# Optimization experiments

Hardware: AMD Instinct MI355X
Metric: run time of the kernel (lower is better)

## Reference

```python
import math
import jax, jax.numpy as jnp
from jax import lax
import numpy as np

D_MODEL = 2048
BATCH = 4
SEQ = 4096
DEPTH = 2

NSA_HEADS = 16
NSA_KV_GROUPS = 4
NSA_HEAD_DIM = 64
NSA_CMP_LEN = 32
NSA_CMP_STRIDE = 16
NSA_CMP_HIDDEN = 256
NSA_SEL_LEN = 64
NSA_SEL_BLOCKS = 16
NSA_WINDOW = 512
DSA_HEADS = 16
DSA_HEAD_DIM = 64
DSA_KV_LATENT = 256
IDX_HEADS = 16
IDX_DIM = 32
DSA_TOPK_MAX = 256
INDEX_SCALE = (IDX_HEADS * IDX_DIM) ** -0.5
D_FF = 5632
REL_BUCKETS = 32
REL_MAX_DIST = 128
TOTAL_HEADS = NSA_HEADS + DSA_HEADS
Q_BLOCK = 128
N_SUBLAYERS = 3
ADA_INIT = 0.5
RMS_EPS = 1e-6
NEG_INF = -1e30
FORCE_BONUS = 1e4

NSA_KV_WIDTH = NSA_KV_GROUPS * NSA_HEAD_DIM
IN_SPLITS = (
    NSA_HEADS * NSA_HEAD_DIM,
    NSA_KV_WIDTH, NSA_KV_WIDTH,
    NSA_KV_WIDTH, NSA_KV_WIDTH,
    NSA_KV_WIDTH, NSA_KV_WIDTH,
    NSA_HEADS * 3,
    DSA_HEADS * DSA_HEAD_DIM,
    DSA_KV_LATENT,
    IDX_HEADS * IDX_DIM,
    IDX_DIM,
    IDX_HEADS,
    2 * D_MODEL,
)
N_IN = sum(IN_SPLITS)


def _rmsnorm(x, g):
    xf = x.astype(jnp.float32)
    y = xf * lax.rsqrt(jnp.mean(xf * xf, axis=-1, keepdims=True) + RMS_EPS)
    return (y * g.astype(jnp.float32)).astype(x.dtype)


def _masked_softmax(s, mask):
    s = jnp.where(mask, s.astype(jnp.float32), NEG_INF)
    m = jnp.max(s, axis=-1, keepdims=True)
    p = jnp.where(mask, jnp.exp(s - m), 0.0)
    return p / jnp.maximum(jnp.sum(p, axis=-1, keepdims=True), 1e-30)


def _t5_bucket(dist):
    n = jnp.maximum(dist, 0)
    exact = REL_BUCKETS // 2
    nf = jnp.maximum(n, 1).astype(jnp.float32)
    large = exact + (jnp.log(nf / exact) / math.log(REL_MAX_DIST / exact)
                     * (REL_BUCKETS - exact)).astype(jnp.int32)
    large = jnp.minimum(large, REL_BUCKETS - 1)
    return jnp.where(n < exact, n, large)


def _to_blocks(a):
    b, s = a.shape[:2]
    return jnp.moveaxis(a.reshape(b, s // Q_BLOCK, Q_BLOCK, *a.shape[2:]), 1, 0)


def _from_blocks(o):
    nq, b, qb, f = o.shape
    return jnp.moveaxis(o, 0, 1).reshape(b, nq * qb, f)


def _swiglu(h, w_i, w_o):
    g, u = jnp.split(h @ w_i, 2, axis=-1)
    return (jax.nn.silu(g) * u) @ w_o


def _modulate(x, g, m):
    return _rmsnorm(x, g) * (1.0 + m[:, 1][:, None, :]) + m[:, 0][:, None, :]


def _nsa(q, kc, vc, ks, vs, kw, vw, gates, pe_k, pe_v, wk1, wk2, wv1, wv2, rel_bias):
    B, S = q.shape[:2]
    H, G, DK = NSA_HEADS, NSA_KV_GROUPS, NSA_HEAD_DIM
    HG = H // G
    scale = DK ** -0.5
    f32 = jnp.float32

    n_cmp = (S - NSA_CMP_LEN) // NSA_CMP_STRIDE + 1
    cmp_start = (np.arange(n_cmp) * NSA_CMP_STRIDE).astype(np.int32)
    blk_idx = cmp_start[:, None] + np.arange(NSA_CMP_LEN, dtype=np.int32)[None, :]
    cmp_end = jnp.asarray(cmp_start + NSA_CMP_LEN - 1)

    def compress(t, pe, w1, w2):
        blocks = jnp.moveaxis(t[:, blk_idx], 3, 2) + pe
        flat = blocks.reshape(B, n_cmp, G, NSA_CMP_LEN * DK)
        return jax.nn.silu(flat @ w1) @ w2

    k_cmp = compress(kc, pe_k, wk1, wk2)
    v_cmp = compress(vc, pe_v, wv1, wv2)

    n_blk = S // NSA_SEL_LEN
    n_sel = min(NSA_SEL_BLOCKS, n_blk)
    sel_start = np.arange(n_blk) * NSA_SEL_LEN
    overlap = jnp.asarray(((cmp_start[:, None] < sel_start[None, :] + NSA_SEL_LEN)
                           & (cmp_start[:, None] + NSA_CMP_LEN > sel_start[None, :])).astype(np.float32))
    k_sb = ks.reshape(B, n_blk, NSA_SEL_LEN, G, DK).transpose(0, 3, 1, 2, 4)
    v_sb = vs.reshape(B, n_blk, NSA_SEL_LEN, G, DK).transpose(0, 3, 1, 2, 4)

    pad = ((0, 0), (NSA_WINDOW, 0), (0, 0), (0, 0))
    kw_pad = jnp.pad(kw, pad)
    vw_pad = jnp.pad(vw, pad)
    table_n = rel_bias[:, :H]
    table_g = table_n.reshape(REL_BUCKETS, G, HG)
    wq = jnp.arange(Q_BLOCK)
    wk = jnp.arange(Q_BLOCK + NSA_WINDOW)
    off_w = wq[:, None] - wk[None, :] + NSA_WINDOW
    bias_w = table_n[_t5_bucket(off_w)].reshape(Q_BLOCK, Q_BLOCK + NSA_WINDOW, G, HG).transpose(0, 2, 3, 1)
    mask_w_rel = (off_w >= 0) & (off_w < NSA_WINDOW)
    bidx = jnp.arange(B)[:, None, None, None]
    gidx = jnp.arange(G)[None, None, :, None]
    blk = jnp.arange(n_blk)

    def block(args):
        i, qb, gb = args
        t = i * Q_BLOCK + wq
        qg = qb.reshape(B, Q_BLOCK, G, HG, DK)
        gg = gb.reshape(B, Q_BLOCK, G, HG, 3)

        dist_c = t[:, None] - cmp_end[None, :]
        bias_c = table_n[_t5_bucket(dist_c)].reshape(Q_BLOCK, n_cmp, G, HG).transpose(0, 2, 3, 1)
        s_c = jnp.einsum('btghd,bngd->btghn', qg, k_cmp).astype(f32) * scale + bias_c
        p_c = _masked_softmax(s_c, (dist_c >= 0)[:, None, None, :])
        o_c = jnp.einsum('btghn,bngd->btghd', p_c.astype(v_cmp.dtype), v_cmp)

        imp = jnp.einsum('btghn,nj->btgj', p_c, overlap)
        cur = t // NSA_SEL_LEN
        forced = (blk[None, :] == 0) | (blk[None, :] == cur[:, None]) | (blk[None, :] == cur[:, None] - 1)
        visible = blk[None, :] * NSA_SEL_LEN <= t[:, None]
        imp = jnp.where(visible[None, :, None, :],
                        imp + jnp.where(forced, FORCE_BONUS, 0.0)[None, :, None, :], NEG_INF)
        _, sel = lax.top_k(imp, n_sel)
        n_tok = n_sel * NSA_SEL_LEN
        k_g = k_sb[bidx, gidx, sel].reshape(B, Q_BLOCK, G, n_tok, DK)
        v_g = v_sb[bidx, gidx, sel].reshape(B, Q_BLOCK, G, n_tok, DK)
        pos = (sel[..., None] * NSA_SEL_LEN + jnp.arange(NSA_SEL_LEN)).reshape(B, Q_BLOCK, G, n_tok)
        dist_s = t[None, :, None, None] - pos
        bias_s = jnp.moveaxis(table_g[_t5_bucket(dist_s), gidx], -1, 3)
        s_s = jnp.einsum('btghd,btgkd->btghk', qg, k_g).astype(f32) * scale + bias_s
        p_s = _masked_softmax(s_s, (dist_s >= 0)[:, :, :, None, :])
        o_s = jnp.einsum('btghk,btgkd->btghd', p_s.astype(v_g.dtype), v_g)

        k_wb = lax.dynamic_slice_in_dim(kw_pad, i * Q_BLOCK, Q_BLOCK + NSA_WINDOW, axis=1)
        v_wb = lax.dynamic_slice_in_dim(vw_pad, i * Q_BLOCK, Q_BLOCK + NSA_WINDOW, axis=1)
        mask_w = mask_w_rel & ((i * Q_BLOCK - NSA_WINDOW + wk) >= 0)[None, :]
        s_w = jnp.einsum('btghd,bsgd->btghs', qg, k_wb).astype(f32) * scale + bias_w
        p_w = _masked_softmax(s_w, mask_w[:, None, None, :])
        o_w = jnp.einsum('btghs,bsgd->btghd', p_w.astype(v_wb.dtype), v_wb)

        o = gg[..., 0:1] * o_c + gg[..., 1:2] * o_s + gg[..., 2:3] * o_w
        return o.reshape(B, Q_BLOCK, H * DK)

    nq = S // Q_BLOCK
    out = lax.map(block, (jnp.arange(nq), _to_blocks(q), _to_blocks(gates)))
    return _from_blocks(out)


def _dsa(q, ckv, qi, ki, wi, w_uk, w_uv, rel_bias):
    B, S = q.shape[:2]
    k_top = min(DSA_TOPK_MAX, S // 4)
    scale = DSA_HEAD_DIM ** -0.5
    table_d = rel_bias[:, NSA_HEADS:]
    bidx = jnp.arange(B)[:, None, None]
    s_pos = jnp.arange(S)

    def block(args):
        i, qb, qib, wib = args
        t = i * Q_BLOCK + jnp.arange(Q_BLOCK)
        idx_logits = jnp.einsum('bthe,bse->bths', qib, ki)
        score = jnp.einsum('bths,bth->bts', jax.nn.relu(idx_logits), wib).astype(jnp.float32)
        score = jnp.where(s_pos[None, None, :] <= t[None, :, None], score, NEG_INF)
        _, idx = lax.top_k(score, k_top)
        c_g = ckv[bidx, idx]
        q_lat = jnp.einsum('bthd,chd->bthc', qb, w_uk)
        dist = t[None, :, None] - idx
        bias = jnp.moveaxis(table_d[_t5_bucket(dist)], -1, 2)
        s = jnp.einsum('bthc,btkc->bthk', q_lat, c_g).astype(jnp.float32) * scale + bias
        p = _masked_softmax(s, (dist >= 0)[:, :, None, :])
        o_lat = jnp.einsum('bthk,btkc->bthc', p.astype(c_g.dtype), c_g)
        o = jnp.einsum('bthc,chd->bthd', o_lat, w_uv)
        return o.reshape(B, Q_BLOCK, DSA_HEADS * DSA_HEAD_DIM)

    nq = S // Q_BLOCK
    out = lax.map(block, (jnp.arange(nq), _to_blocks(q), _to_blocks(qi), _to_blocks(wi)))
    return _from_blocks(out)


def _mixer(h, w_in, pe_k, pe_v, wk1, wk2, wv1, wv2, g_kv, w_uk, w_uv,
           w_up_nsa, w_up_dsa, w_out, rel_bias):
    B, S, D = h.shape
    cuts = [int(v) for v in np.cumsum(IN_SPLITS)[:-1]]
    (q_n, kc, vc, ks, vs, kw, vw, g_n, q_d, ckv, qi, ki, wi, a_m) = jnp.split(h @ w_in, cuts, axis=-1)
    kv_shape = (B, S, NSA_KV_GROUPS, NSA_HEAD_DIM)
    o_n = _nsa(q_n.reshape(B, S, NSA_HEADS, NSA_HEAD_DIM),
               kc.reshape(kv_shape), vc.reshape(kv_shape),
               ks.reshape(kv_shape), vs.reshape(kv_shape),
               kw.reshape(kv_shape), vw.reshape(kv_shape),
               jax.nn.sigmoid(g_n).reshape(B, S, NSA_HEADS, 3),
               pe_k, pe_v, wk1, wk2, wv1, wv2, rel_bias)
    o_d = _dsa(q_d.reshape(B, S, DSA_HEADS, DSA_HEAD_DIM),
               _rmsnorm(ckv, g_kv),
               qi.reshape(B, S, IDX_HEADS, IDX_DIM), ki, wi * INDEX_SCALE,
               w_uk, w_uv, rel_bias)
    a_m = jax.nn.sigmoid(a_m).reshape(B, S, 2, D)
    y = a_m[:, :, 0] * (o_n @ w_up_nsa) + a_m[:, :, 1] * (o_d @ w_up_dsa)
    return y @ w_out


def setup_inputs(seed: int = 0) -> dict:
    key = jax.random.key(seed)
    k = jax.random.split(key, 24)
    f32 = jnp.float32
    D = D_MODEL

    def nrm(kk, shape, s):
        return jax.random.normal(kk, shape, f32) * s

    cmp_in = NSA_CMP_LEN * NSA_HEAD_DIM
    return {
        "x": nrm(k[0], (BATCH, SEQ, D), 1.0),
        "c": nrm(k[1], (BATCH, D), 1.0),
# ... rest of the reference not shown
```

## Files before the change

### kernel.hip

```cpp
#include <hip/hip_runtime.h>
#include <cstdio>
#include <cstdint>


#ifndef PHM
#define PHM 0xffff
#endif
#define PHON(k) (((PHM) >> (k)) & 1)
#ifndef REP_P0
#define REP_P0 1
#endif
#ifndef REP_FFI
#define REP_FFI 1
#endif
#ifndef REP_FFO
#define REP_FFO 1
#endif
#ifndef REP_WIN
#define REP_WIN 1
#endif
#ifndef REP_UP
#define REP_UP 1
#endif
#ifndef REP_MOD
// ... 209 lines not shown
constexpr size_t WS_CMPH = WS_OLAT + (size_t)M * 4096 * 2;
constexpr size_t WS_KCMP = WS_CMPH + (size_t)2 * 4096 * 256 * 2;
constexpr size_t WS_ON = WS_KCMP + (size_t)2 * 16 * 256 * 64 * 2;
constexpr size_t WS_OD = WS_ON + SZ_QN;
constexpr size_t WS_WC1 = WS_OD + SZ_QN;
constexpr size_t WS_WC2 = WS_WC1 + (size_t)DEPTH * 512 * 2048 * 2;
constexpr size_t WS_B1 = WS_WC2 + (size_t)DEPTH * 2 * 64 * 256 * 2;
constexpr size_t WS_WUK = WS_B1 + 4096;
constexpr size_t WS_WUVT = WS_WUK + (size_t)DEPTH * 256 * 1024 * 2;
constexpr size_t WS_END = WS_WUVT + (size_t)DEPTH * 1024 * 256 * 2;
constexpr size_t WS_YT = WS_ACT;
constexpr size_t WS_Y = WS_H;
constexpr float QSCALE = 0.125f * 1.4426950408889634f, LOG2E = 1.4426950408889634f, INDEX_SCALE = 0.04419417382415922f;

constexpr int CW_TMO = 0, CW_CODE = 1;
constexpr int CW_BAR = 4096;

constexpr int RING_OFF = 0, RING_BYTES = 131072;
constexpr int LDSCTL_OFF = RING_BYTES, MISC_OFF = LDSCTL_OFF + 320;
constexpr int EXTRA_OFF = 132096;
constexpr int LDS_BYTES = 163840;

#define GAS __attribute__((address_space(1)))
#define LAS __attribute__((address_space(3)))
typedef unsigned short bf16;
typedef unsigned v4u __attribute__((ext_vector_type(4)));
typedef float f32x4 __attribute__((ext_vector_type(4)));
typedef short bf16x8 __attribute__((ext_vector_type(8)));
typedef GAS unsigned gu32;
#define RLX_AGENT __ATOMIC_RELAXED, __HIP_MEMORY_SCOPE_AGENT
#define LDS_WAIT() asm volatile("s_waitcnt lgkmcnt(0)" ::: "memory")
#define VM_WAIT() asm volatile("s_waitcnt vmcnt(0)" ::: "memory")
__device__ __forceinline__ unsigned f2bf(float f) { unsigned u = __builtin_bit_cast(unsigned, f); return (u + 0x7fffu + ((u >> 16) & 1u)) >> 16; }
__device__ __forceinline__ unsigned pk2(float lo, float hi) { return pg8::cvt_pk_bf16(lo, hi); }
typedef __bf16 hbf2 __attribute__((ext_vector_type(2)));
typedef float hf2 __attribute__((ext_vector_type(2)));
__device__ __forceinline__ unsigned cvtpk(float lo, float hi) { const hf2 v = {lo, hi}; return __builtin_bit_cast(unsigned, __builtin_convertvector(v, hbf2)); }
template <class T> __device__ __forceinline__ T* launder(T* p) { asm volatile("" : "+s"(p)); return p; }

#define XB_TMO      128
#define XB_XCNT(j)  (256  + 64 * (j))
#define XB_XSUB(j)  (1280 + 64 * (j))
#define XB_XGEN(j)  (2304 + 64 * (j))
#define XB_TOP      3328
#define XB_TOPGEN   3392
#define XCD_BAR_WORDS 3456
#define XB_SPIN_CAP (1u << 25)

__device__ __forceinline__ unsigned xb_ld(unsigned* p)              { return __hip_atomic_load(p, __ATOMIC_RELAXED, __HIP_MEMORY_SCOPE_AGENT); }
__device__ __forceinline__ unsigned xb_add(unsigned* p, unsigned v) { return __hip_atomic_fetch_add(p, v, __ATOMIC_RELAXED, __HIP_MEMORY_SCOPE_AGENT); }
__device__ __forceinline__ unsigned xb_xcc_id() { return (unsigned)__builtin_amdgcn_s_getreg((3 << 11) | 20) & 0xFu; }
#define XB_SPIN(cond, bar) do { unsigned _sp = 0; while (cond) { __builtin_amdgcn_s_sleep(1); \
    if ((++_sp & 255u) == 0u) { if (xb_ld(&(bar)[XB_TMO])) break; if (_sp > XB_SPIN_CAP) { atomicAdd(&(bar)[XB_TMO], 1u); break; } } } } while (0)

struct XcdBarrier { unsigned* bar; unsigned x; volatile LAS unsigned* st; };

__device__ __forceinline__ XcdBarrier xcd_barrier_post(unsigned* bar, volatile LAS unsigned* st) {
    XcdBarrier b; b.bar = bar; b.x = xb_xcc_id(); b.st = st;
    if (threadIdx.x == 0) (void)xb_add(&bar[XB_XCNT(b.x)], 1u);
    return b;
}
__device__ __forceinline__ void xcd_barrier_complete(unsigned* bar, unsigned x, unsigned& nloc, unsigned& nx) {
    const unsigned G = gridDim.x * gridDim.y * gridDim.z;
    unsigned sum, cnt, mine, sp = 0u;
    for (;;) {
        sum = 0u; cnt = 0u; mine = 0u;
#pragma unroll
// ... 59 lines not shown
    v += __builtin_amdgcn_update_dpp(0, v, 0x4E, 0xf, 0xf, true);
    v += __builtin_amdgcn_update_dpp(0, v, 0x141, 0xf, 0xf, true);
    v += __builtin_amdgcn_update_dpp(0, v, 0x140, 0xf, 0xf, true);
    return (__builtin_amdgcn_readlane(v, 0) + __builtin_amdgcn_readlane(v, 16)) + (__builtin_amdgcn_readlane(v, 32) + __builtin_amdgcn_readlane(v, 48));
}
__device__ __forceinline__ float wave_sum(float v) {
    v += swz<1>(v); v += swz<2>(v); v += swz<4>(v); v += swz<8>(v); v += swz<16>(v);
    return xsum32(v);
}
__device__ __forceinline__ float silu_f(float g) { return g * __builtin_amdgcn_rcpf(1.0f + __builtin_amdgcn_exp2f(-1.4426950408889634f * g)); }
__device__ __forceinline__ float sigmoid_f(float g) { return __builtin_amdgcn_rcpf(1.0f + __builtin_amdgcn_exp2f(-1.4426950408889634f * g)); }

struct MapIdent { __device__ __forceinline__ int operator()(int n) const { return n; } };
struct MapFfnIn {
    __device__ __forceinline__ int operator()(int n) const { const int isu = n >= FF, c = isu ? n - FF : n; return (c >> 7) * 256 + isu * 128 + (c & 127); } };
struct MapWin {
    __device__ __forceinline__ int operator()(int n) const { return n < 2560 ? n : (n < 2608 ? n + 1840 : (n < 4448 ? n - 48 : n + 160)); } };
template <class Map>
__device__ __forceinline__ void p0_transpose_item(const float* W, int K, int N, bf16* WT, const Map& mp, LAS float* scr, int item, int lane, int ldk = 0, int koff = 0) {
    if (ldk == 0) ldk = K;
    const int nblk = N / 32, kb = item / nblk, nb = item % nblk, k0 = 64 * kb, n0 = 32 * nb;
    float tv[32];
    { const GAS float* wp = (const GAS float*)(W + (size_t)(k0 + (lane >> 5)) * N + n0 + (lane & 31));
#pragma unroll
      for (int i = 0; i < 32; ++i) tv[i] = wp[(size_t)(2 * i) * N]; }
#pragma unroll
    for (int i = 0; i < 32; ++i) scr[(2 * i + (lane >> 5)) * 33 + (lane & 31)] = tv[i];
    LDS_WAIT(); asm volatile("" ::: "memory");
    const int c = lane & 7;
#pragma unroll
    for (int j = 0; j < 4; ++j) { const int n = (lane >> 3) + 8 * j; const LAS float* s = scr + (8 * c) * 33 + n;
        v4u o; o.x = pk2(s[0 * 33], s[1 * 33]); o.y = pk2(s[2 * 33], s[3 * 33]); o.z = pk2(s[4 * 33], s[5 * 33]); o.w = pk2(s[6 * 33], s[7 * 33]);
        *(GAS v4u*)(WT + (size_t)mp(n0 + n) * ldk + koff + k0 + 8 * c) = o; }
    LDS_WAIT(); asm volatile("" ::: "memory");
}

struct Args { const float* in[22]; float* out; unsigned char* ws; int ph_lo, ph_hi, li, pad; };

struct EpiSwiglu {
    static constexpr bool PERM = true; static constexpr bool HAS_MID = false;
    bf16* O;
    __device__ __forceinline__ void operator()(const pg8::f32x4 (&acc)[2][2][4][2], const pg8::Unit& u, int wr, int wc, int fr, int fq) const {
        const int row0 = u.pm * 256 + wr * 64 + fr, col0 = u.pn * 128 + wc * 32 + 8 * fq;
        bf16* base = O + (size_t)row0 * FF + col0;
#pragma unroll
        for (int ai = 0; ai < 2; ++ai)
#pragma unroll
            for (int m = 0; m < 4; ++m) {
                pg8::u32x4 w;
                { const pg8::f32x4 g = acc[ai][0][m][0], uu = acc[ai][1][m][0];
                  w.x = pg8::cvt_pk_bf16(silu_f(g[0]) * uu[0], silu_f(g[1]) * uu[1]); w.y = pg8::cvt_pk_bf16(silu_f(g[2]) * uu[2], silu_f(g[3]) * uu[3]); }
                { const pg8::f32x4 g = acc[ai][0][m][1], uu = acc[ai][1][m][1];
                  w.z = pg8::cvt_pk_bf16(silu_f(g[0]) * uu[0], silu_f(g[1]) * uu[1]); w.w = pg8::cvt_pk_bf16(silu_f(g[2]) * uu[2], silu_f(g[3]) * uu[3]); }
                *(pg8::u32x4*)(base + (size_t)(ai * 128 + m * 16) * FF) = w;
                asm volatile("" ::: "memory");
            }
    }
};
struct EpiResid {
    static constexpr bool PERM = false; static constexpr bool HAS_MID = false;
    const float* xin; float* xout; const float* gate;
    float coef;
    __device__ __forceinline__ void operator()(const pg8::f32x4 (&acc)[2][2][4][2], const pg8::Unit& u, int wr, int wc, int fr, int fq) const {
        const int b = u.pm >> 4;
        const int row0 = u.pm * 256 + wr * 64 + fr, col0 = u.pn * 256 + wc * 32 + 4 * fq;
        pg8::f32x4 gv[2][2];
// ... 657 lines not shown
            int base = 0, eqb = 0;
#pragma unroll
            for (int g4 = 0; g4 < 16; ++g4) {
                if (4 * g4 <= cmax) {
#pragma unroll
                    for (int c = 4 * g4; c < 4 * g4 + 4; ++c) {
                        const bool eq = sc[c] == thr; const u64 meq = __ballot(eq);
                        const bool sel = (sc[c] > thr) || (eq && (eqb + mbcnt64(meq) < need));
                        const u64 ms = __ballot(sel);
                        if (sel) idxl[base + mbcnt64(ms)] = (unsigned short)(64 * c + lane);
                        base += __builtin_popcountll(ms); eqb += __builtin_popcountll(meq);
                    }
                }
            }
            }
#undef DSA_COUNT_L
#undef DSA_COUNT
        }
    }
    for (int rep_a = 0; rep_a < REP_DSA_ATT; ++rep_a) {
    bf16x8 qf[8];
    { const bf16* qp = QLAT + row * 4096 + fr * 256 + 8 * fq;
#pragma unroll
      for (int ks = 0; ks < 8; ++ks) qf[ks] = *(const GAS bf16x8*)(qp + 32 * ks); }
    f32x4 o[16];
#pragma unroll
    for (int ct = 0; ct < 16; ++ct) o[ct] = (f32x4){0.f, 0.f, 0.f, 0.f};
    float m = -1e30f, l = 0.f;
    const int nhc = (nsel + 15) >> 4;
    const GAS char* Cbase = (const GAS char*)(CKVN + (size_t)b * SEQ * 256) + fq * 16;
    bf16x8 crA[8], crB[8];
#define DSA_LOADT(cr, hc) do { const GAS char* src_ = Cbase + (size_t)idxl[16 * (hc) + fr] * 512; \
        _Pragma("unroll") for (int ks = 0; ks < 8; ++ks) cr[ks] = *(const GAS bf16x8*)(src_ + ks * 64); } while (0)
#define DSA_PV(pb_, rbase) do { \
        _Pragma("unroll") for (int cb = 0; cb < 2; ++cb) { s16x4 tf_[8];                      \
            _Pragma("unroll") for (int c8 = 0; c8 < 8; ++c8) tf_[c8] = __builtin_bit_cast(s16x4, __builtin_amdgcn_ds_read_tr16_b64_v4i16((LAS s16x4*)((rbase) + (8 * cb + c8) * 512))); \
            __builtin_amdgcn_sched_barrier(0); \
            _Pragma("unroll") for (int c8 = 0; c8 < 8; ++c8) o[8 * cb + c8] = __builtin_amdgcn_mfma_f32_16x16x16bf16_1k(tf_[c8], pb_, o[8 * cb + c8], 0, 0, 0); \
            __builtin_amdgcn_sched_barrier(0); } \
    } while (0)
#define DSA_PAIR(hc) do { \
        const bool two_ = (hc) + 1 < nhc; \
        const s16x4 iaA = *(LAS const s16x4*)(idxl + 16 * (hc) + 4 * fq), iaB = *(LAS const s16x4*)(idxl + 16 * (hc) + 16 + 4 * fq); \
        f32x4 s0 = {0.f, 0.f, 0.f, 0.f}, s1 = {0.f, 0.f, 0.f, 0.f}; \
        _Pragma("unroll") for (int ks = 0; ks < 8; ++ks) s0 = MFMA16(crA[ks], qf[ks], s0); \
        if (two_) { _Pragma("unroll") for (int ks = 0; ks < 8; ++ks) s1 = MFMA16(crB[ks], qf[ks], s1); } \
        _Pragma("unroll") for (int ks = 0; ks < 8; ++ks) *(LAS bf16x8*)(Cb + (4 * ks + fq) * 256 + fr * 16) = crA[ks]; \
        if (two_) { _Pragma("unroll") for (int ks = 0; ks < 8; ++ks) *(LAS bf16x8*)(Cb + 8192 + (4 * ks + fq) * 256 + fr * 16) = crB[ks]; } \
        if ((hc) + 2 < nhc) DSA_LOADT(crA, (hc) + 2); \
        if ((hc) + 3 < nhc) DSA_LOADT(crB, (hc) + 3); \
        float sv[8], bz[8]; \
        _Pragma("unroll") for (int r = 0; r < 4; ++r) { bz[r] = lut[min(max(t - (int)(unsigned short)iaA[r], 0), 127)]; bz[4 + r] = lut[min(max(t - (int)(unsigned short)iaB[r], 0), 127)]; } \
        _Pragma("unroll") for (int r = 0; r < 4; ++r) { const float va_ = s0[r] * QSCALE + bz[r], vb_ = s1[r] * QSCALE + bz[4 + r]; \
            sv[r] = (16 * (hc) + 4 * fq + r < nsel) ? va_ : -INFINITY; sv[4 + r] = (16 * (hc) + 16 + 4 * fq + r < nsel) ? vb_ : -INFINITY; } \
        float mx = fmaxf(fmaxf(fmaxf(sv[0], sv[1]), fmaxf(sv[2], sv[3])), fmaxf(fmaxf(sv[4], sv[5]), fmaxf(sv[6], sv[7]))); \
        mx = xmax16(mx); mx = xmax32(mx); \
        const float mn = fmaxf(m, mx), alpha = __builtin_amdgcn_exp2f(m - mn); m = mn; \
        float sum = 0.f; \
        _Pragma("unroll") for (int r = 0; r < 8; ++r) { sv[r] = __builtin_amdgcn_exp2f(sv[r] - mn); sum += sv[r]; } \
        l = l * alpha + sum; \
        if (__any(alpha != 1.0f)) { _Pragma("unroll") for (int ct = 0; ct < 16; ++ct) o[ct] = o[ct] * alpha; } \
        pg8::u32x2 pwA, pwB; pwA.x = cvtpk(sv[0], sv[1]); pwA.y = cvtpk(sv[2], sv[3]); pwB.x = cvtpk(sv[4], sv[5]); pwB.y = cvtpk(sv[6], sv[7]); \
        const s16x4 pbA = __builtin_bit_cast(s16x4, pwA), pbB = __builtin_bit_cast(s16x4, pwB); \
        DSA_PV(pbA, rb); \
        if (two_) DSA_PV(pbB, rb + 8192); \
    } while (0)
    LAS const unsigned char* rb = Cb + ((fr & 3) >> 1) * 256 + (4 * fq + (fr >> 2)) * 16 + (fr & 1) * 8;
    DSA_LOADT(crA, 0); if (nhc > 1) DSA_LOADT(crB, 1);
    for (int hc = 0; hc < nhc; hc += 2) DSA_PAIR(hc);
#undef DSA_PAIR
#undef DSA_PV
#undef DSA_LOADT
    const float lt = xsum16(l); const float ltt = xsum32(lt); const float inv = ltt > 0.f ? 1.0f / ltt : 0.f;
    asm volatile("s_waitcnt lgkmcnt(0)" ::: "memory");
    bf16* op = OLAT + row * 4096 + fr * 256 + 4 * fq;
#pragma unroll
    for (int ct = 0; ct < 16; ++ct) *(GAS unsigned long long*)(op + 16 * ct) = (unsigned long long)pk2(o[ct][0] * inv, o[ct][1] * inv) | ((unsigned long long)pk2(o[ct][2] * inv, o[ct][3] * inv) << 32);
    }
}

__device__ __forceinline__ void p0_prologue(Frame& F, const Args& a) {
    unsigned char* ws = a.ws;
    {
        LAS float* cact = (LAS float*)(F.lds + RING_OFF);
        LAS float* red = (LAS float*)(F.lds + RING_OFF + 32768);
        const float* c = a.in[1];
        for (int i = F.tid; i < NB * D; i += NWAVES * 64) cact[i] = silu_f(c[i]);
        __syncthreads();
        float* MOD = (float*)(ws + WS_MOD);
        const int cg = F.tid & 7, kg = F.tid >> 3;
        constexpr int NIT = DEPTH * (NMOD / 32);
        for (int it = F.vcu; it < NIT; it += F.G) {
            const int l = it / (NMOD / 32), j0 = (it % (NMOD / 32)) * 32;
            const float* W = a.in[2] + (size_t)l * D * NMOD + j0 + 4 * cg;
            f32x4 acc[4] = {{0.f, 0.f, 0.f, 0.f}, {0.f, 0.f, 0.f, 0.f}, {0.f, 0.f, 0.f, 0.f}, {0.f, 0.f, 0.f, 0.f}};
#pragma unroll 16
            for (int kk = 0; kk < 32; ++kk) { const int k = kg * 32 + kk; const f32x4 w = *(const GAS f32x4*)(W + (size_t)k * NMOD);
#pragma unroll
                for (int b = 0; b < 4; ++b) acc[b] += w * cact[b * D + k]; }
#pragma unroll
            for (int b = 0; b < 4; ++b) *(LAS f32x4*)(red + (kg * 4 + b) * 32 + 4 * cg) = acc[b];
            __syncthreads();
            if (F.tid < 128) { const int b = F.tid >> 5, col = F.tid & 31; float sm = 0.f;
#pragma unroll 16
              for (int q = 0; q < 64; ++q) sm += red[(q * 4 + b) * 32 + col];
              MOD[((size_t)l * NB + b) * NMOD + j0 + col] = sm + a.in[3][(size_t)l * NMOD + j0 + col]; }
            __syncthreads();
        }
    }
    LAS float* scr = (LAS float*)(F.lds + RING_OFF + F.wave * 16384);
    const int gw = F.vcu * NWAVES + F.wave, NGW = F.G * NWAVES;
    constexpr int I_FI = (D / 64) * (2 * FF / 32), I_FO = (FF / 64) * (D / 32), I_WIN = (D / 64) * (NIN / 32), I_UP = (1024 / 64) * (D / 32), I_WO = (D / 64) * (D / 32);
    constexpr int PER_L = 2 * I_FI + 2 * I_FO + I_WIN + 2 * I_UP + I_WO;
    for (int it = gw; it < DEPTH * PER_L; it += NGW) {
        const int l = it / PER_L; int r = it % PER_L;
        if (r < 2 * I_FI) { const int f = r / I_FI; p0_transpose_item(a.in[5] + ((size_t)l * 2 + f) * D * 2 * FF, D, 2 * FF, (bf16*)(ws + WS_WFI + ((size_t)l * 2 + f) * SZ_WFI1), MapFfnIn(), scr, r % I_FI, F.lane); continue; } r -= 2 * I_FI;
        if (r < 2 * I_FO) { const int f = r / I_FO; p0_transpose_item(a.in[6] + ((size_t)l * 2 + f) * FF * D, FF, D, (bf16*)(ws + WS_WFO + ((size_t)l * 2 + f) * SZ_WFO1), MapIdent(), scr, r % I_FO, F.lane); continue; } r -= 2 * I_FO;
        if (r < I_WIN) { p0_transpose_item(a.in[7] + (size_t)l * D * NIN, D, NIN, (bf16*)(ws + WS_WIN + (size_t)l * SZ_WIN1), MapWin(), scr, r, F.lane); continue; } r -= I_WIN;
        if (r < I_UP) { p0_transpose_item(a.in[17] + (size_t)l * 1024 * D, 1024, D, (bf16*)(ws + WS_WUPN + (size_t)l * 2 * SZ_WUP1), MapIdent(), scr, r, F.lane, 2048, 0); continue; } r -= I_UP;
        if (r < I_UP) { p0_transpose_item(a.in[18] + (size_t)l * 1024 * D, 1024, D, (bf16*)(ws + WS_WUPN + (size_t)l * 2 * SZ_WUP1), MapIdent(), scr, r, F.lane, 2048, 1024); continue; } r -= I_UP;
        p0_transpose_item(a.in[19] + (size_t)l * D * D, D, D, (bf16*)(ws + WS_WOUT + (size_t)l * SZ_WOUT1), MapIdent(), scr, r, F.lane);
    }
    for (int l = 0; l < DEPTH; ++l) { GAS v4u* p = (GAS v4u*)(ws + WS_WIN + (size_t)l * SZ_WIN1 + (size_t)4448 * D * 2);
        for (int i = gw * 64 + F.lane; i < 160 * D * 2 / 16; i += NGW * 64) p[i] = (v4u){0u, 0u, 0u, 0u}; }
    { constexpr int I_C1 = (2048 / 64) * (256 / 32), I_C2 = (256 / 64) * (64 / 32), I_UV = (256 / 64) * (1024 / 32), PER = 2 * I_C1 + 2 * I_C2 + I_UV;
      for (int it = gw; it < DEPTH * PER; it += NGW) { const int l = it / PER; int r = it % PER;
        if (r < 2 * I_C1) { const int kv = r / I_C1; p0_transpose_item(a.in[kv ? 12 : 10] + (size_t)l * 2048 * 256, 2048, 256, (bf16*)(ws + WS_WC1) + ((size_t)l * 512 + kv * 256) * 2048, MapIdent(), scr, r % I_C1, F.lane); continue; } r -= 2 * I_C1;
        if (r < 2 * I_C2) { const int kv = r / I_C2; p0_transpose_item(a.in[kv ? 13 : 11] + (size_t)l * 256 * 64, 256, 64, (bf16*)(ws + WS_WC2) + ((size_t)l * 2 + kv) * 64 * 256, MapIdent(), scr, r % I_C2, F.lane); continue; } r -= 2 * I_C2;
        p0_transpose_item(a.in[16] + (size_t)l * 256 * 1024, 256, 1024, (bf16*)(ws + WS_WUVT) + (size_t)l * 1024 * 256, MapIdent(), scr, r, F.lane); } }
    { const float* src = a.in[15]; bf16* dst = (bf16*)(ws + WS_WUK);
      for (int i = gw * 64 + F.lane; i < DEPTH * 256 * 1024 / 4; i += NGW * 64) { const f32x4 v = *(const GAS f32x4*)(src + 4 * (size_t)i);
          *(GAS unsigned long long*)(dst + 4 * (size_t)i) = (unsigned long long)pk2(v.x, v.y) | ((unsigned long long)pk2(v.z, v.w) << 32); } }
    for (int it = gw; it < DEPTH * 2 * 4; it += NGW) { const int l = it >> 3, kv = (it >> 2) & 1, j = (it & 3) * 64 + F.lane;
        const float* pe = a.in[kv ? 9 : 8] + (size_t)l * 2048; const float* w1 = a.in[kv ? 12 : 10] + (size_t)l * 2048 * 256 + j; float s = 0.f;
        for (int k = 0; k < 2048; ++k) s += pe[k] * w1[(size_t)k * 256];
        ((float*)(ws + WS_B1))[(l * 2 + kv) * 256 + j] = s; }
}

__global__ void __launch_bounds__(NWAVES * 64, 2) mk_fwd(Args args) {
    extern __shared__ __attribute__((aligned(16))) unsigned char lds[];
    Frame F;
    F.lds = (LAS unsigned char*)lds;
    F.MISC = (volatile LAS unsigned*)(F.lds + MISC_OFF);
    F.tid = threadIdx.x; F.lane = F.tid & 63; F.wave = __builtin_amdgcn_readfirstlane(F.tid >> 6);
    F.G = gridDim.x; { const int bx = blockIdx.x; F.vcu = (F.G % 8 == 0) ? (bx % 8) * (F.G / 8) + bx / 8 : bx; }
    unsigned char* ws = args.ws;
    F.ctl = (gu32*)(ws + WS_CTL);
    for (int u = F.tid; u < (LDS_BYTES - LDSCTL_OFF) / 4; u += NWAVES * 64) ((LAS unsigned*)(F.lds + LDSCTL_OFF))[u] = 0u;
    __syncthreads();
    XcdBarrier bar = xcd_barrier_post((unsigned*)(F.ctl + CW_BAR) + args.li * XCD_BAR_WORDS, F.MISC + 8);
    const int lo = args.ph_lo, hi = args.ph_hi;
#define IN(k) (lo <= (k) && (k) < hi)
#define SEAM(k) do { if ((k) + 1 < hi) xcd_barrier(bar, F.wave); } while (0)

    if (IN(0)) { for (int rep = 0; rep < REP_P0; ++rep) { p0_prologue(F, args); if (rep + 1 < REP_P0) __syncthreads(); } SEAM(0); }

    for (int ll = 0; ll < DEPTH * REP_ALL; ++ll) { const int l = ll % DEPTH;
        const int pb = 1 + l * NPL;
        if (PHON(0) && IN(pb + 0)) { unsigned char* w = launder(ws); Frame Fp = refresh(F); const float* xin0 = (l == 0) ? launder(args.in[0]) : (const float*)(w + WS_X);
            for (int rep = 0; rep < REP_MOD; ++rep) modulate_phase(Fp, xin0, (bf16*)(w + WS_H), launder(args.in[4]) + (size_t)l * 3 * D, (const float*)(w + WS_MOD) + (size_t)l * NB * NMOD); SEAM(pb + 0); }
        if (PHON(1) && IN(pb + 1)) { unsigned char* w = launder(ws); Frame Fp = refresh(F);
            pg8::Gemm g{(const bf16*)(w + WS_H), (const bf16*)(w + WS_WFI + ((size_t)l * 2 + 0) * SZ_WFI1), M, 2 * FF, D, D, D}; pg8::StaticOrder S; S.init(M, 2 * FF, Fp.G, (int)blockIdx.x);
            EpiSwiglu E{(bf16*)(w + WS_ACT)};
            for (int rep = 0; rep < REP_FFI; ++rep) pg8::gemm_phase<EpiSwiglu, pg8::StaticOrder, true, true>(Fp.lds + RING_OFF, g, S, E, Fp.wave);
            SEAM(pb + 1);
        }
        if (PHON(2) && IN(pb + 2)) { unsigned char* w = launder(ws); Frame Fp = refresh(F); const float* xin0 = (l == 0) ? launder(args.in[0]) : (const float*)(w + WS_X);
            pg8::Gemm g{(const bf16*)(w + WS_ACT), (const bf16*)(w + WS_WFO + ((size_t)l * 2 + 0) * SZ_WFO1), M, D, FF, FF, FF}; pg8::StaticOrder S; S.init(M, D, Fp.G, (int)blockIdx.x);
            EpiResid E{xin0, (float*)(w + WS_X), (const float*)(w + WS_MOD) + (size_t)l * NB * NMOD + 2 * D, 0.5f};
            for (int rep = 0; rep < (l == 0 ? REP_FFO : 1); ++rep) pg8::gemm_phase<EpiResid, pg8::StaticOrder, true, true>(Fp.lds + RING_OFF, g, S, E, Fp.wave);
            SEAM(pb + 2);
        }
        if (PHON(3) && IN(pb + 3)) { unsigned char* w = launder(ws); Frame Fp = refresh(F);
            for (int rep = 0; rep < REP_MOD; ++rep) modulate_phase(Fp, (const float*)(w + WS_X), (bf16*)(w + WS_H), launder(args.in[4]) + (size_t)l * 3 * D + D, (const float*)(w + WS_MOD) + (size_t)l * NB * NMOD + 3 * D); SEAM(pb + 3); }
        if (PHON(4) && IN(pb + 4)) { unsigned char* w = launder(ws); Frame Fp = refresh(F);
            pg8::Gemm g{(const bf16*)(w + WS_H), (const bf16*)(w + WS_WIN + (size_t)l * SZ_WIN1), M, NINP, D, D, D}; pg8::StaticOrder S; S.init(M, NINP, Fp.G, (int)blockIdx.x);
            EpiWin E{w};
            for (int rep = 0; rep < REP_WIN; ++rep) pg8::gemm_phase<EpiWin, pg8::StaticOrder, true, true>(Fp.lds + RING_OFF, g, S, E, Fp.wave);
            SEAM(pb + 4);
        }
        if (PHON(5) && IN(pb + 5)) { unsigned char* w = launder(ws); Frame Fp = refresh(F);
            const int ncmp = Fp.G > 64 ? 32 : 0;
            const bool spread = (Fp.G == 256);
            const bool iscmp = ncmp == 0 || (spread ? (Fp.vcu & 31) < 4 : Fp.vcu < ncmp);
            const int crank = spread ? (Fp.vcu >> 5) * 4 + (Fp.vcu & 31) : Fp.vcu;
            const int trank = spread ? (Fp.vcu >> 5) * 28 + (Fp.vcu & 31) - 4 : Fp.vcu - ncmp;
            if (iscmp) {
                pg8::Gemm g{(const bf16*)(w + WS_KV), (const bf16*)(w + WS_WC1 + (size_t)l * 512 * 2048 * 2), 8192, 512, 2048, 1024, 2048}; CmpOrder S{ncmp ? ncmp : Fp.G, ncmp ? crank : Fp.vcu};
                EpiCmp1 E{(bf16*)(w + WS_CMPH), (const float*)(w + WS_B1) + l * 512};
                pg8::gemm_phase<EpiCmp1, CmpOrder, true, true>(Fp.lds + RING_OFF, g, S, E, Fp.wave);
                if (ncmp) cmp2_items((const bf16*)(w + WS_CMPH), (const bf16*)(w + WS_WC2) + (size_t)l * 2 * 64 * 256, (bf16*)(w + WS_KCMP), crank * 16, crank * 16 + 16, Fp.wave, NWAVES, Fp.lane);
            }
            if (ncmp == 0 || !iscmp) { const int tr_ = ncmp ? trank : Fp.vcu; const int w0 = tr_ * NWAVES + Fp.wave, nw = (Fp.G - ncmp) * NWAVES;
                for (int rep = 0; rep < REP_THIN; ++rep) ckvnorm_rows((const float*)(w + WS_CKVR), (bf16*)(w + WS_CKVN), launder(args.in[14]) + l * 256, w0, nw, Fp.lane);
                for (int rep = 0; rep < REP_THIN; ++rep) qlat_items((const bf16*)(w + WS_QD), (const bf16*)(w + WS_WUK) + (size_t)l * 256 * 1024, (bf16*)(w + WS_QLAT), tr_ >> 1, (Fp.G - ncmp) >> 1, tr_ & 1, Fp.wave, Fp.lane); }
            SEAM(pb + 5);
        }
        if (PHON(6) && IN(pb + 6) && !(F.G > 64)) { unsigned char* w = launder(ws); Frame Fp = refresh(F);
            for (int kvh = 0; kvh < 2; ++kvh) cmp2_items((const bf16*)(w + WS_CMPH), (const bf16*)(w + WS_WC2) + (size_t)l * 2 * 64 * 256, (bf16*)(w + WS_KCMP), 256 * kvh, 256 * kvh + 256, Fp.vcu * NWAVES + Fp.wave, Fp.G * NWAVES, Fp.lane);
            SEAM(pb + 6);
        }
        if (PHON(7) && IN(pb + 7)) { unsigned char* w = launder(ws); Frame Fp = refresh(F);
            build_luts(Fp, launder(args.in[20]));
            if (Fp.G == 256) {
                const int b = Fp.vcu >> 6, g = (Fp.vcu >> 4) & 3, s = Fp.vcu & 15; int itc = 0;
#pragma unroll 1
                for (int qq = 0; qq < 4 * REP_NSA; ++qq) { const int q = qq & 3; const int i = (q == 0) ? s : (q == 1) ? 31 - s : (q == 2) ? 32 + s : 63 - s;
#ifndef NO_NSA
                    nsa_unit(Fp, b, g, i, (const bf16*)(w + WS_QN), (const bf16*)(w + WS_KV), (const bf16*)(w + WS_KCMP), (const float*)(w + WS_GN), (bf16*)(w + WS_ON), itc);
#endif
                }
                __syncthreads();
                const int j = (Fp.vcu & 63) * NWAVES + Fp.wave;
#pragma unroll 1
                for (int kk = 0; kk < 8 * REP_DSA; ++kk) { const int k = (Fp.wave & 4) ? 7 - (kk & 7) : (kk & 7); const int t = 512 * k + ((k & 1) ? 511 - j : j);
#ifndef NO_DSA
                    dsa_token(Fp, b, t, (const bf16*)(w + WS_QI), (const bf16*)(w + WS_KI), (const float*)(w + WS_WI), (const bf16*)(w + WS_CKVN), (const bf16*)(w + WS_QLAT), (bf16*)(w + WS_OLAT));
#endif
                }
            }
            SEAM(pb + 7);
        }
        if (PHON(8) && IN(pb + 8)) { unsigned char* w = launder(ws); Frame Fp = refresh(F);
            for (int rep = 0; rep < REP_THIN; ++rep) od_items((const bf16*)(w + WS_OLAT), (const bf16*)(w + WS_WUVT) + (size_t)l * 1024 * 256, (bf16*)(w + WS_ON), Fp.vcu, Fp.G, Fp.wave, Fp.lane);
            SEAM(pb + 8);
        }
        if (PHON(9) && IN(pb + 9)) { unsigned char* w = launder(ws); Frame Fp = refresh(F);
            pg8::Gemm g{(const bf16*)(w + WS_ON), (const bf16*)(w + WS_WUPN + (size_t)l * 2 * SZ_WUP1), M, D, 2048, 2048, 2048}; pg8::StaticOrder S; S.init(M, D, Fp.G, (int)blockIdx.x);
// ... 50 lines not shown
```

Measured before the change: 7.940 ms.

## Widen weight transpose tiles, split DSA pair loop, simplify compress-phase CU assignment

The weight-prep transpose now handles 64x64 tiles, packing to bf16 before the LDS stage, which halves LDS traffic and the number of work items. The DSA attention inner loop goes from processing two key tiles per step to one tile at a time, with a separate softmax update for each. The compress-phase CU assignment drops the spread-across-XCD mapping and uses contiguous CU ranks again. pk2 reverts to software rounding. These changes touch unrelated parts of the kernel, and the DSA split adds more rescale steps and cross-lane reductions.

```diff
diff --git a/kernel.hip b/kernel.hip
--- a/kernel.hip
+++ b/kernel.hip
@@ -265,7 +265,7 @@
 #define LDS_WAIT() asm volatile("s_waitcnt lgkmcnt(0)" ::: "memory")
 #define VM_WAIT() asm volatile("s_waitcnt vmcnt(0)" ::: "memory")
 __device__ __forceinline__ unsigned f2bf(float f) { unsigned u = __builtin_bit_cast(unsigned, f); return (u + 0x7fffu + ((u >> 16) & 1u)) >> 16; }
-__device__ __forceinline__ unsigned pk2(float lo, float hi) { return pg8::cvt_pk_bf16(lo, hi); }
+__device__ __forceinline__ unsigned pk2(float lo, float hi) { return f2bf(lo) | (f2bf(hi) << 16); }
 typedef __bf16 hbf2 __attribute__((ext_vector_type(2)));
 typedef float hf2 __attribute__((ext_vector_type(2)));
 __device__ __forceinline__ unsigned cvtpk(float lo, float hi) { const hf2 v = {lo, hi}; return __builtin_bit_cast(unsigned, __builtin_convertvector(v, hbf2)); }
@@ -391,6 +391,25 @@
     for (int j = 0; j < 4; ++j) { const int n = (lane >> 3) + 8 * j; const LAS float* s = scr + (8 * c) * 33 + n;
         v4u o; o.x = pk2(s[0 * 33], s[1 * 33]); o.y = pk2(s[2 * 33], s[3 * 33]); o.z = pk2(s[4 * 33], s[5 * 33]); o.w = pk2(s[6 * 33], s[7 * 33]);
         *(GAS v4u*)(WT + (size_t)mp(n0 + n) * ldk + koff + k0 + 8 * c) = o; }
+    LDS_WAIT(); asm volatile("" ::: "memory");
+}
+template <class Map>
+__device__ __forceinline__ void p0_transpose_item64(const float* W, int K, int N, bf16* WT, const Map& mp, LAS unsigned* scr, int item, int lane, int ldk = 0, int koff = 0) {
+    if (ldk == 0) ldk = K;
+    const int nblk = (N + 63) / 64, kb = item / nblk, nb = item % nblk, k0 = 64 * kb, n0 = 64 * nb;
+    const bool ok = n0 + lane < N;
+    float tv[64];
+    { const GAS float* wp = (const GAS float*)(W + (size_t)k0 * N + n0 + (ok ? lane : 0));
+#pragma unroll
+      for (int i = 0; i < 64; ++i) tv[i] = wp[(size_t)i * N]; }
+#pragma unroll
+    for (int j = 0; j < 32; ++j) scr[j * 65 + lane] = pg8::cvt_pk_bf16(tv[2 * j], tv[2 * j + 1]);
+    LDS_WAIT(); asm volatile("" ::: "memory");
+    const int c = lane & 7;
+#pragma unroll
+    for (int jj = 0; jj < 8; ++jj) { const int n = (lane >> 3) + 8 * jj; const LAS unsigned* q = scr + (4 * c) * 65 + n;
+        v4u o; o.x = q[0]; o.y = q[65]; o.z = q[130]; o.w = q[195];
+        if (n0 + n < N) *(GAS v4u*)(WT + (size_t)mp(n0 + n) * ldk + koff + k0 + 8 * c) = o; }
     LDS_WAIT(); asm volatile("" ::: "memory");
 }
 
@@ -1114,44 +1133,37 @@
     bf16x8 crA[8], crB[8];
 #define DSA_LOADT(cr, hc) do { const GAS char* src_ = Cbase + (size_t)idxl[16 * (hc) + fr] * 512; \
         _Pragma("unroll") for (int ks = 0; ks < 8; ++ks) cr[ks] = *(const GAS bf16x8*)(src_ + ks * 64); } while (0)
-#define DSA_PV(pb_, rbase) do { \
-        _Pragma("unroll") for (int cb = 0; cb < 2; ++cb) { s16x4 tf_[8];                      \
-            _Pragma("unroll") for (int c8 = 0; c8 < 8; ++c8) tf_[c8] = __builtin_bit_cast(s16x4, __builtin_amdgcn_ds_read_tr16_b64_v4i16((LAS s16x4*)((rbase) + (8 * cb + c8) * 512))); \
-            __builtin_amdgcn_sched_barrier(0); \
-            _Pragma("unroll") for (int c8 = 0; c8 < 8; ++c8) o[8 * cb + c8] = __builtin_amdgcn_mfma_f32_16x16x16bf16_1k(tf_[c8], pb_, o[8 * cb + c8], 0, 0, 0); \
-            __builtin_amdgcn_sched_barrier(0); } \
-    } while (0)
-#define DSA_PAIR(hc) do { \
-        const bool two_ = (hc) + 1 < nhc; \
-        const s16x4 iaA = *(LAS const s16x4*)(idxl + 16 * (hc) + 4 * fq), iaB = *(LAS const s16x4*)(idxl + 16 * (hc) + 16 + 4 * fq); \
-        f32x4 s0 = {0.f, 0.f, 0.f, 0.f}, s1 = {0.f, 0.f, 0.f, 0.f}; \
-        _Pragma("unroll") for (int ks = 0; ks < 8; ++ks) s0 = MFMA16(crA[ks], qf[ks], s0); \
-        if (two_) { _Pragma("unroll") for (int ks = 0; ks < 8; ++ks) s1 = MFMA16(crB[ks], qf[ks], s1); } \
-        _Pragma("unroll") for (int ks = 0; ks < 8; ++ks) *(LAS bf16x8*)(Cb + (4 * ks + fq) * 256 + fr * 16) = crA[ks]; \
-        if (two_) { _Pragma("unroll") for (int ks = 0; ks < 8; ++ks) *(LAS bf16x8*)(Cb + 8192 + (4 * ks + fq) * 256 + fr * 16) = crB[ks]; } \
-        if ((hc) + 2 < nhc) DSA_LOADT(crA, (hc) + 2); \
-        if ((hc) + 3 < nhc) DSA_LOADT(crB, (hc) + 3); \
-        float sv[8], bz[8]; \
-        _Pragma("unroll") for (int r = 0; r < 4; ++r) { bz[r] = lut[min(max(t - (int)(unsigned short)iaA[r], 0), 127)]; bz[4 + r] = lut[min(max(t - (int)(unsigned short)iaB[r], 0), 127)]; } \
-        _Pragma("unroll") for (int r = 0; r < 4; ++r) { const float va_ = s0[r] * QSCALE + bz[r], vb_ = s1[r] * QSCALE + bz[4 + r]; \
-            sv[r] = (16 * (hc) + 4 * fq + r < nsel) ? va_ : -INFINITY; sv[4 + r] = (16 * (hc) + 16 + 4 * fq + r < nsel) ? vb_ : -INFINITY; } \
-        float mx = fmaxf(fmaxf(fmaxf(sv[0], sv[1]), fmaxf(sv[2], sv[3])), fmaxf(fmaxf(sv[4], sv[5]), fmaxf(sv[6], sv[7]))); \
+#define DSA_TILE(cr, hc) do { \
+        const s16x4 ia = *(LAS const s16x4*)(idxl + 16 * (hc) + 4 * fq); \
+        f32x4 s0 = {0.f, 0.f, 0.f, 0.f}; \
+        _Pragma("unroll") for (int ks = 0; ks < 8; ++ks) s0 = MFMA16(cr[ks], qf[ks], s0); \
+        _Pragma("unroll") for (int ks = 0; ks < 8; ++ks) *(LAS bf16x8*)(Cb + (4 * ks + fq) * 256 + fr * 16) = cr[ks]; \
+        if ((hc) + 2 < nhc) DSA_LOADT(cr, (hc) + 2); \
+        float sv[4], bz[4]; \
+        _Pragma("unroll") for (int r = 0; r < 4; ++r) bz[r] = lut[min(max(t - (int)(unsigned short)ia[r], 0), 127)];     \
+        _Pragma("unroll") for (int r = 0; r < 4; ++r) { const float v_ = s0[r] * QSCALE + bz[r]; sv[r] = (16 * (hc) + 4 * fq + r < nsel) ? v_ : -INFINITY; } \
+        float mx = fmaxf(fmaxf(sv[0], sv[1]), fmaxf(sv[2], sv[3])); \
         mx = xmax16(mx); mx = xmax32(mx); \
         const float mn = fmaxf(m, mx), alpha = __builtin_amdgcn_exp2f(m - mn); m = mn; \
         float sum = 0.f; \
-        _Pragma("unroll") for (int r = 0; r < 8; ++r) { sv[r] = __builtin_amdgcn_exp2f(sv[r] - mn); sum += sv[r]; } \
+        _Pragma("unroll") for (int r = 0; r < 4; ++r) { sv[r] = __builtin_amdgcn_exp2f(sv[r] - mn); sum += sv[r]; } \
         l = l * alpha + sum; \
         if (__any(alpha != 1.0f)) { _Pragma("unroll") for (int ct = 0; ct < 16; ++ct) o[ct] = o[ct] * alpha; } \
-        pg8::u32x2 pwA, pwB; pwA.x = cvtpk(sv[0], sv[1]); pwA.y = cvtpk(sv[2], sv[3]); pwB.x = cvtpk(sv[4], sv[5]); pwB.y = cvtpk(sv[6], sv[7]); \
-        const s16x4 pbA = __builtin_bit_cast(s16x4, pwA), pbB = __builtin_bit_cast(s16x4, pwB); \
-        DSA_PV(pbA, rb); \
-        if (two_) DSA_PV(pbB, rb + 8192); \
+        pg8::u32x2 pw; pw.x = cvtpk(sv[0], sv[1]); pw.y = cvtpk(sv[2], sv[3]); \
+        const s16x4 pb = __builtin_bit_cast(s16x4, pw); \
+        _Pragma("unroll") for (int cb = 0; cb < 2; ++cb) { s16x4 tf_[8];                      \
+            _Pragma("unroll") for (int c8 = 0; c8 < 8; ++c8) tf_[c8] = __builtin_bit_cast(s16x4, __builtin_amdgcn_ds_read_tr16_b64_v4i16((LAS s16x4*)(rb + (8 * cb + c8) * 512))); \
+            __builtin_amdgcn_sched_barrier(0); \
+            _Pragma("unroll") for (int c8 = 0; c8 < 8; ++c8) o[8 * cb + c8] = __builtin_amdgcn_mfma_f32_16x16x16bf16_1k(tf_[c8], pb, o[8 * cb + c8], 0, 0, 0); \
+            __builtin_amdgcn_sched_barrier(0); } \
     } while (0)
     LAS const unsigned char* rb = Cb + ((fr & 3) >> 1) * 256 + (4 * fq + (fr >> 2)) * 16 + (fr & 1) * 8;
     DSA_LOADT(crA, 0); if (nhc > 1) DSA_LOADT(crB, 1);
-    for (int hc = 0; hc < nhc; hc += 2) DSA_PAIR(hc);
-#undef DSA_PAIR
-#undef DSA_PV
+    for (int hc = 0; hc < nhc; hc += 2) {
+        DSA_TILE(crA, hc);
+        if (hc + 1 < nhc) DSA_TILE(crB, hc + 1);
+    }
+#undef DSA_TILE
 #undef DSA_LOADT
     const float lt = xsum16(l); const float ltt = xsum32(lt); const float inv = ltt > 0.f ? 1.0f / ltt : 0.f;
     asm volatile("s_waitcnt lgkmcnt(0)" ::: "memory");
@@ -1192,16 +1204,17 @@
     }
     LAS float* scr = (LAS float*)(F.lds + RING_OFF + F.wave * 16384);
     const int gw = F.vcu * NWAVES + F.wave, NGW = F.G * NWAVES;
-    constexpr int I_FI = (D / 64) * (2 * FF / 32), I_FO = (FF / 64) * (D / 32), I_WIN = (D / 64) * (NIN / 32), I_UP = (1024 / 64) * (D / 32), I_WO = (D / 64) * (D / 32);
+    constexpr int I_FI = (D / 64) * (2 * FF / 64), I_FO = (FF / 64) * (D / 64), I_WIN = (D / 64) * ((NIN + 63) / 64), I_UP = (1024 / 64) * (D / 64), I_WO = (D / 64) * (D / 64);
     constexpr int PER_L = 2 * I_FI + 2 * I_FO + I_WIN + 2 * I_UP + I_WO;
+    LAS unsigned* scu = (LAS unsigned*)scr;
     for (int it = gw; it < DEPTH * PER_L; it += NGW) {
         const int l = it / PER_L; int r = it % PER_L;
-        if (r < 2 * I_FI) { const int f = r / I_FI; p0_transpose_item(a.in[5] + ((size_t)l * 2 + f) * D * 2 * FF, D, 2 * FF, (bf16*)(ws + WS_WFI + ((size_t)l * 2 + f) * SZ_WFI1), MapFfnIn(), scr, r % I_FI, F.lane); continue; } r -= 2 * I_FI;
-        if (r < 2 * I_FO) { const int f = r / I_FO; p0_transpose_item(a.in[6] + ((size_t)l * 2 + f) * FF * D, FF, D, (bf16*)(ws + WS_WFO + ((size_t)l * 2 + f) * SZ_WFO1), MapIdent(), scr, r % I_FO, F.lane); continue; } r -= 2 * I_FO;
-        if (r < I_WIN) { p0_transpose_item(a.in[7] + (size_t)l * D * NIN, D, NIN, (bf16*)(ws + WS_WIN + (size_t)l * SZ_WIN1), MapWin(), scr, r, F.lane); continue; } r -= I_WIN;
-        if (r < I_UP) { p0_transpose_item(a.in[17] + (size_t)l * 1024 * D, 1024, D, (bf16*)(ws + WS_WUPN + (size_t)l * 2 * SZ_WUP1), MapIdent(), scr, r, F.lane, 2048, 0); continue; } r -= I_UP;
-        if (r < I_UP) { p0_transpose_item(a.in[18] + (size_t)l * 1024 * D, 1024, D, (bf16*)(ws + WS_WUPN + (size_t)l * 2 * SZ_WUP1), MapIdent(), scr, r, F.lane, 2048, 1024); continue; } r -= I_UP;
-        p0_transpose_item(a.in[19] + (size_t)l * D * D, D, D, (bf16*)(ws + WS_WOUT + (size_t)l * SZ_WOUT1), MapIdent(), scr, r, F.lane);
+        if (r < 2 * I_FI) { const int f = r / I_FI; p0_transpose_item64(a.in[5] + ((size_t)l * 2 + f) * D * 2 * FF, D, 2 * FF, (bf16*)(ws + WS_WFI + ((size_t)l * 2 + f) * SZ_WFI1), MapFfnIn(), scu, r % I_FI, F.lane); continue; } r -= 2 * I_FI;
+        if (r < 2 * I_FO) { const int f = r / I_FO; p0_transpose_item64(a.in[6] + ((size_t)l * 2 + f) * FF * D, FF, D, (bf16*)(ws + WS_WFO + ((size_t)l * 2 + f) * SZ_WFO1), MapIdent(), scu, r % I_FO, F.lane); continue; } r -= 2 * I_FO;
+        if (r < I_WIN) { p0_transpose_item64(a.in[7] + (size_t)l * D * NIN, D, NIN, (bf16*)(ws + WS_WIN + (size_t)l * SZ_WIN1), MapWin(), scu, r, F.lane); continue; } r -= I_WIN;
+        if (r < I_UP) { p0_transpose_item64(a.in[17] + (size_t)l * 1024 * D, 1024, D, (bf16*)(ws + WS_WUPN + (size_t)l * 2 * SZ_WUP1), MapIdent(), scu, r, F.lane, 2048, 0); continue; } r -= I_UP;
+        if (r < I_UP) { p0_transpose_item64(a.in[18] + (size_t)l * 1024 * D, 1024, D, (bf16*)(ws + WS_WUPN + (size_t)l * 2 * SZ_WUP1), MapIdent(), scu, r, F.lane, 2048, 1024); continue; } r -= I_UP;
+        p0_transpose_item64(a.in[19] + (size_t)l * D * D, D, D, (bf16*)(ws + WS_WOUT + (size_t)l * SZ_WOUT1), MapIdent(), scu, r, F.lane);
     }
     for (int l = 0; l < DEPTH; ++l) { GAS v4u* p = (GAS v4u*)(ws + WS_WIN + (size_t)l * SZ_WIN1 + (size_t)4448 * D * 2);
         for (int i = gw * 64 + F.lane; i < 160 * D * 2 / 16; i += NGW * 64) p[i] = (v4u){0u, 0u, 0u, 0u}; }
@@ -1263,19 +1276,15 @@
         }
         if (PHON(5) && IN(pb + 5)) { unsigned char* w = launder(ws); Frame Fp = refresh(F);
             const int ncmp = Fp.G > 64 ? 32 : 0;
-            const bool spread = (Fp.G == 256);
-            const bool iscmp = ncmp == 0 || (spread ? (Fp.vcu & 31) < 4 : Fp.vcu < ncmp);
-            const int crank = spread ? (Fp.vcu >> 5) * 4 + (Fp.vcu & 31) : Fp.vcu;
-            const int trank = spread ? (Fp.vcu >> 5) * 28 + (Fp.vcu & 31) - 4 : Fp.vcu - ncmp;
-            if (iscmp) {
-                pg8::Gemm g{(const bf16*)(w + WS_KV), (const bf16*)(w + WS_WC1 + (size_t)l * 512 * 2048 * 2), 8192, 512, 2048, 1024, 2048}; CmpOrder S{ncmp ? ncmp : Fp.G, ncmp ? crank : Fp.vcu};
+            if (Fp.vcu < ncmp || ncmp == 0) {
+                pg8::Gemm g{(const bf16*)(w + WS_KV), (const bf16*)(w + WS_WC1 + (size_t)l * 512 * 2048 * 2), 8192, 512, 2048, 1024, 2048}; CmpOrder S{ncmp ? ncmp : Fp.G, Fp.vcu};
                 EpiCmp1 E{(bf16*)(w + WS_CMPH), (const float*)(w + WS_B1) + l * 512};
                 pg8::gemm_phase<EpiCmp1, CmpOrder, true, true>(Fp.lds + RING_OFF, g, S, E, Fp.wave);
-                if (ncmp) cmp2_items((const bf16*)(w + WS_CMPH), (const bf16*)(w + WS_WC2) + (size_t)l * 2 * 64 * 256, (bf16*)(w + WS_KCMP), crank * 16, crank * 16 + 16, Fp.wave, NWAVES, Fp.lane);
+                if (ncmp) cmp2_items((const bf16*)(w + WS_CMPH), (const bf16*)(w + WS_WC2) + (size_t)l * 2 * 64 * 256, (bf16*)(w + WS_KCMP), Fp.vcu * 16, Fp.vcu * 16 + 16, Fp.wave, NWAVES, Fp.lane);
             }
-            if (ncmp == 0 || !iscmp) { const int tr_ = ncmp ? trank : Fp.vcu; const int w0 = tr_ * NWAVES + Fp.wave, nw = (Fp.G - ncmp) * NWAVES;
+            if (Fp.vcu >= ncmp) { const int w0 = (Fp.vcu - ncmp) * NWAVES + Fp.wave, nw = (Fp.G - ncmp) * NWAVES;
                 for (int rep = 0; rep < REP_THIN; ++rep) ckvnorm_rows((const float*)(w + WS_CKVR), (bf16*)(w + WS_CKVN), launder(args.in[14]) + l * 256, w0, nw, Fp.lane);
-                for (int rep = 0; rep < REP_THIN; ++rep) qlat_items((const bf16*)(w + WS_QD), (const bf16*)(w + WS_WUK) + (size_t)l * 256 * 1024, (bf16*)(w + WS_QLAT), tr_ >> 1, (Fp.G - ncmp) >> 1, tr_ & 1, Fp.wave, Fp.lane); }
+                for (int rep = 0; rep < REP_THIN; ++rep) qlat_items((const bf16*)(w + WS_QD), (const bf16*)(w + WS_WUK) + (size_t)l * 256 * 1024, (bf16*)(w + WS_QLAT), (Fp.vcu - ncmp) >> 1, (Fp.G - ncmp) >> 1, (Fp.vcu - ncmp) & 1, Fp.wave, Fp.lane); }
             SEAM(pb + 5);
         }
         if (PHON(6) && IN(pb + 6) && !(F.G > 64)) { unsigned char* w = launder(ws); Frame Fp = refresh(F);
```

New measurement: 7.916 ms (median of 2 runs). Within noise of the previous version (-0.3%).
